# Kernel tuning notes

Hardware: AMD Instinct MI355X
Metric: run time of the kernel (lower is better)

Reference implementation:

```python
"""One inference step of a hybrid decoder trunk (parallel head groups: S5 diagonal SSM + HGRN2 gated linear recurrence, dense SwiGLU FFN).

Inputs:
  x_prompt      (BATCH, SEQ, D_MODEL)       new sequences, positions 0..SEQ-1
  x_sample      (DEC_BATCH, DEC_SEQ, D_MODEL) new tokens of running sequences at positions PAST_LEN..PAST_LEN+DEC_SEQ-1
  state_s5_re   (DEPTH, DEC_BATCH, S5_GROUPS, S5_STATE)  real part of S5 complex state
  state_s5_im   (DEPTH, DEC_BATCH, S5_GROUPS, S5_STATE)  imaginary part of S5 complex state
  state_hgrn    (DEPTH, DEC_BATCH, HG_HEADS, HG_HEAD_DIM, HG_HEAD_DIM)  HGRN2 matrix state
  + weights (leading DEPTH axis where per-layer; lb_param shared across layers)
Output tuple:
  (y_prompt (BATCH, SEQ, D_MODEL), y_sample (DEC_BATCH, DEC_SEQ, D_MODEL),
   s5_re_prompt (DEPTH, BATCH, S5_GROUPS, S5_STATE), s5_im_prompt (same), hgrn_prompt (DEPTH, BATCH, HG_HEADS, HG_HEAD_DIM, HG_HEAD_DIM),
   s5_re_sample (DEPTH, DEC_BATCH, S5_GROUPS, S5_STATE), s5_im_sample (same), hgrn_sample (DEPTH, DEC_BATCH, HG_HEADS, HG_HEAD_DIM, HG_HEAD_DIM))
"""
import math
import jax, jax.numpy as jnp
from jax import lax

D_MODEL = 1024
BATCH = 8
SEQ = 2048
DEPTH = 1
DEC_BATCH = 128
DEC_SEQ = 8

MIX_WIDTH = D_MODEL
S5_WIDTH = MIX_WIDTH // 2
S5_GROUP = 16
S5_GROUPS = S5_WIDTH // S5_GROUP
S5_STATE = 64
HG_WIDTH = MIX_WIDTH - S5_WIDTH
HG_HEAD_DIM = 128
HG_HEADS = HG_WIDTH // HG_HEAD_DIM
HG_CHUNK = 64
IN_COLS = S5_WIDTH + 4 * HG_WIDTH
D_FF = ((-(-8 * D_MODEL // 3) + 255) // 256) * 256
EPS = 1e-6
DT_MIN = 1e-3
DT_MAX = 1e-1


def rmsnorm(x, g):
    xf = x.astype(jnp.float32)
    r = xf * lax.rsqrt(jnp.mean(xf * xf, axis=-1, keepdims=True) + EPS)
    return (r * g.astype(jnp.float32)).astype(x.dtype)


def s5_discretize(a_re, a_im, log_dt, b_re, b_im):
    """Zero-order hold: Abar = exp(A dt), Bbar = (Abar - 1)/A * B (complex, as re/im pairs)."""
    f32 = jnp.float32
    a_re = a_re.astype(f32); a_im = a_im.astype(f32)
    dt = jnp.exp(log_dt.astype(f32))[:, None]
    mag = jnp.exp(a_re * dt)
    ab_re = mag * jnp.cos(a_im * dt)
    ab_im = mag * jnp.sin(a_im * dt)
    den = a_re * a_re + a_im * a_im
    nr = ab_re - 1.0
    ni = ab_im
    f_re = (nr * a_re + ni * a_im) / den
    f_im = (ni * a_re - nr * a_im) / den
    b_re = b_re.astype(f32); b_im = b_im.astype(f32)
    bb_re = f_re[..., None] * b_re - f_im[..., None] * b_im
    bb_im = f_re[..., None] * b_im + f_im[..., None] * b_re
    return ab_re, ab_im, bb_re, bb_im


def s5_combine(e1, e2):
    a1r, a1i, b1r, b1i = e1
    a2r, a2i, b2r, b2i = e2
    return (a2r * a1r - a2i * a1i,
            a2r * a1i + a2i * a1r,
            a2r * b1r - a2i * b1i + b2r,
            a2r * b1i + a2i * b1r + b2i)


def s5_mixer(u, h0_re, h0_im, a_re, a_im, log_dt, b_re, b_im, c_re, c_im, d_skip, w_glu):
    """u: (B, T, S5_WIDTH); h0: (B, G, N). Returns GLU output and final complex state."""
    f32 = jnp.float32
    B_, T, _ = u.shape
    ab_re, ab_im, bb_re, bb_im = s5_discretize(a_re, a_im, log_dt, b_re, b_im)
    uf = u.astype(f32)
    ug = uf.reshape(B_, T, S5_GROUPS, S5_GROUP)
    bu_re = jnp.einsum('btgc,gnc->btgn', ug, bb_re)
    bu_im = jnp.einsum('btgc,gnc->btgn', ug, bb_im)
    h0_re = h0_re.astype(f32); h0_im = h0_im.astype(f32)
    bu_re = bu_re.at[:, 0].add(ab_re * h0_re - ab_im * h0_im)
    bu_im = bu_im.at[:, 0].add(ab_re * h0_im + ab_im * h0_re)
    a_r = jnp.broadcast_to(ab_re, bu_re.shape)
    a_i = jnp.broadcast_to(ab_im, bu_im.shape)
    _, _, h_re, h_im = lax.associative_scan(s5_combine, (a_r, a_i, bu_re, bu_im), axis=1)
    y = (jnp.einsum('btgn,gcn->btgc', h_re, c_re.astype(f32))
         - jnp.einsum('btgn,gcn->btgc', h_im, c_im.astype(f32)))
    y = y.reshape(B_, T, S5_WIDTH) + d_skip.astype(f32) * uf
    g = jax.nn.gelu(y)
    out = g * jax.nn.sigmoid(g @ w_glu.astype(f32))
    return out.astype(u.dtype), h_re[:, -1], h_im[:, -1]


def hgrn2_mixer(q, fz, iv, og, lb, s0, g_norm):
    """q, fz, iv, og: (B, T, HG_WIDTH); lb: (HG_WIDTH,); s0: (B, H, dk, dv).
    f = lb + (1-lb) sigmoid(fz); S_t = diag(f_t) S_{t-1} + (1-f_t) outer i_t; o_t = S_t^T q_t."""
    f32 = jnp.float32
    B_, T, _ = q.shape
    f = lb + (1.0 - lb) * jax.nn.sigmoid(fz.astype(f32))
    log_f = jnp.log(f)
    k = 1.0 - f
    chunk = math.gcd(HG_CHUNK, T)
    n_chunks = T // chunk

    def to_chunks(t):
        t = t.astype(f32).reshape(B_, n_chunks, chunk, HG_HEADS, HG_HEAD_DIM)
        return t.transpose(1, 0, 3, 2, 4)

    qc, kc, vc, lc = (to_chunks(t) for t in (q, k, iv, log_f))
    causal = jnp.tril(jnp.ones((chunk, chunk), dtype=bool))[:, :, None]

    def step(S, xs):
        qb, kb, vb, lfb = xs
        G = jnp.cumsum(lfb, axis=-2)
        diff = G[..., :, None, :] - G[..., None, :, :]
        decay = jnp.where(causal, jnp.exp(jnp.where(causal, diff, 0.0)), 0.0)
        att = jnp.einsum('bhtk,bhsk,bhtsk->bhts', qb, kb, decay)
        o = (jnp.einsum('bhts,bhsv->bhtv', att, vb)
             + jnp.einsum('bhtk,bhkv->bhtv', qb * jnp.exp(G), S))
        g_last = G[..., -1:, :]
        S_new = (jnp.exp(g_last[..., 0, :])[..., None] * S
                 + jnp.einsum('bhsk,bhsv->bhkv', kb * jnp.exp(g_last - G), vb))
        return S_new, o

    S_last, o = lax.scan(step, s0.astype(f32), (qc, kc, vc, lc))
    o = o.transpose(1, 0, 3, 2, 4).reshape(B_, T, HG_HEADS, HG_HEAD_DIM)
    o = o * lax.rsqrt(jnp.mean(o * o, axis=-1, keepdims=True) + EPS) * g_norm.astype(f32)
    gate = jax.nn.silu(og.astype(f32)).reshape(B_, T, HG_HEADS, HG_HEAD_DIM)
    o = (o * gate).reshape(B_, T, HG_WIDTH)
    return o.astype(q.dtype), S_last


def trunk(x, st_re, st_im, st_hg, lb_param, norm_mix, w_in, s5_a_re, s5_a_im, s5_log_dt,
          s5_b_re, s5_b_im, s5_c_re, s5_c_im, s5_d, s5_w_glu, hg_norm, w_out,
          norm_ffn, w_gate, w_up, w_down, norm_final):
    lb_all = jnp.cumsum(jax.nn.softmax(lb_param.astype(jnp.float32), axis=0), axis=0)
    new_re, new_im, new_hg = [], [], []
    for l in range(DEPTH):
        h = rmsnorm(x, norm_mix[l])
        proj = h @ w_in[l]
        u = proj[..., :S5_WIDTH]
        q = proj[..., S5_WIDTH:S5_WIDTH + HG_WIDTH]
        fz = proj[..., S5_WIDTH + HG_WIDTH:S5_WIDTH + 2 * HG_WIDTH]
        iv = proj[..., S5_WIDTH + 2 * HG_WIDTH:S5_WIDTH + 3 * HG_WIDTH]
        og = proj[..., S5_WIDTH + 3 * HG_WIDTH:]
        y5, h_re, h_im = s5_mixer(u, st_re[l], st_im[l], s5_a_re[l], s5_a_im[l], s5_log_dt[l],
                                  s5_b_re[l], s5_b_im[l], s5_c_re[l], s5_c_im[l], s5_d[l], s5_w_glu[l])
        yh, S_hg = hgrn2_mixer(q, fz, iv, og, lb_all[l], st_hg[l], hg_norm[l])
        x = x + jnp.concatenate([y5, yh], axis=-1) @ w_out[l]
        h2 = rmsnorm(x, norm_ffn[l])
        x = x + (jax.nn.silu(h2 @ w_gate[l]) * (h2 @ w_up[l])) @ w_down[l]
        new_re.append(h_re); new_im.append(h_im); new_hg.append(S_hg)
    y = rmsnorm(x, norm_final)
    return y, jnp.stack(new_re), jnp.stack(new_im), jnp.stack(new_hg)


def setup_inputs(seed: int = 0) -> dict:
    key = jax.random.key(seed)
    ks = jax.random.split(key, 32)
    f32 = jnp.float32
    nrm = lambda k, s, sc: jax.random.normal(k, s, f32) * sc
    n_idx = jnp.arange(S5_STATE, dtype=f32)
    a_re = -0.5 * jnp.exp(nrm(ks[5], (DEPTH, S5_GROUPS, S5_STATE), 0.02))
    a_im = jnp.pi * n_idx + nrm(ks[6], (DEPTH, S5_GROUPS, S5_STATE), 0.01)
    log_dt = jax.random.uniform(ks[7], (DEPTH, S5_GROUPS), f32, math.log(DT_MIN), math.log(DT_MAX))
    return {
        "x_prompt": nrm(ks[0], (BATCH, SEQ, D_MODEL), 1.0),
        "x_sample": nrm(ks[1], (DEC_BATCH, DEC_SEQ, D_MODEL), 1.0),
        "state_s5_re": nrm(ks[2], (DEPTH, DEC_BATCH, S5_GROUPS, S5_STATE), 0.5),
        "state_s5_im": nrm(ks[3], (DEPTH, DEC_BATCH, S5_GROUPS, S5_STATE), 0.5),
        "state_hgrn": nrm(ks[4], (DEPTH, DEC_BATCH, HG_HEADS, HG_HEAD_DIM, HG_HEAD_DIM), 0.5),
        "lb_param": nrm(ks[8], (DEPTH + 1, HG_WIDTH), 0.5),
        "norm_mix": 1.0 + nrm(ks[9], (DEPTH, D_MODEL), 0.02),
        "w_in": nrm(ks[10], (DEPTH, D_MODEL, IN_COLS), D_MODEL ** -0.5),
        "s5_a_re": a_re,
        "s5_a_im": a_im,
        "s5_log_dt": log_dt,
        "s5_b_re": nrm(ks[11], (DEPTH, S5_GROUPS, S5_STATE, S5_GROUP), (2 * S5_GROUP) ** -0.5),
        "s5_b_im": nrm(ks[12], (DEPTH, S5_GROUPS, S5_STATE, S5_GROUP), (2 * S5_GROUP) ** -0.5),
        "s5_c_re": nrm(ks[13], (DEPTH, S5_GROUPS, S5_GROUP, S5_STATE), (2 * S5_STATE) ** -0.5),
        "s5_c_im": nrm(ks[14], (DEPTH, S5_GROUPS, S5_GROUP, S5_STATE), (2 * S5_STATE) ** -0.5),
        "s5_d": nrm(ks[15], (DEPTH, S5_WIDTH), 1.0),
        "s5_w_glu": nrm(ks[16], (DEPTH, S5_WIDTH, S5_WIDTH), S5_WIDTH ** -0.5),
        "hg_norm": 1.0 + nrm(ks[17], (DEPTH, HG_HEAD_DIM), 0.02),
        "w_out": nrm(ks[18], (DEPTH, MIX_WIDTH, D_MODEL), MIX_WIDTH ** -0.5),
        "norm_ffn": 1.0 + nrm(ks[19], (DEPTH, D_MODEL), 0.02),
        "w_gate": nrm(ks[20], (DEPTH, D_MODEL, D_FF), D_MODEL ** -0.5),
        "w_up": nrm(ks[21], (DEPTH, D_MODEL, D_FF), D_MODEL ** -0.5),
        "w_down": nrm(ks[22], (DEPTH, D_FF, D_MODEL), D_FF ** -0.5),
        "norm_final": 1.0 + nrm(ks[23], (D_MODEL,), 0.02),
    }


def reference(x_prompt, x_sample, state_s5_re, state_s5_im, state_hgrn, lb_param, norm_mix, w_in,
              s5_a_re, s5_a_im, s5_log_dt, s5_b_re, s5_b_im, s5_c_re, s5_c_im, s5_d, s5_w_glu,
              hg_norm, w_out, norm_ffn, w_gate, w_up, w_down, norm_final):
    f32 = jnp.float32
    bp = x_prompt.shape[0]
    zero_re = jnp.zeros((DEPTH, bp, S5_GROUPS, S5_STATE), f32)
    zero_hg = jnp.zeros((DEPTH, bp, HG_HEADS, HG_HEAD_DIM, HG_HEAD_DIM), f32)
    y_prompt, p_re, p_im, p_hg = trunk(
        x_prompt, zero_re, zero_re, zero_hg, lb_param, norm_mix, w_in, s5_a_re, s5_a_im, s5_log_dt,
        s5_b_re, s5_b_im, s5_c_re, s5_c_im, s5_d, s5_w_glu, hg_norm, w_out,
        norm_ffn, w_gate, w_up, w_down, norm_final)
    y_sample, s_re, s_im, s_hg = trunk(
        x_sample, state_s5_re, state_s5_im, state_hgrn, lb_param, norm_mix, w_in, s5_a_re, s5_a_im,
        s5_log_dt, s5_b_re, s5_b_im, s5_c_re, s5_c_im, s5_d, s5_w_glu, hg_norm, w_out,
        norm_ffn, w_gate, w_up, w_down, norm_final)
    return (y_prompt, y_sample, p_re, p_im, p_hg, s_re, s_im, s_hg)
```

## Files before the change

kernel.hip:

```cpp
#include <hip/hip_runtime.h>
#include <hip/hip_cooperative_groups.h>
#include <cstdio>
#include <cstdint>
namespace cg = cooperative_groups;
#define MK_N_LAUNCHES 1
namespace pg8 {
#define PG8_LAS __attribute__((address_space(3)))
typedef unsigned short bf16_t;
typedef short bf16x8 __attribute__((ext_vector_type(8)));
typedef float f32x4 __attribute__((ext_vector_type(4)));
typedef unsigned u32x4 __attribute__((ext_vector_type(4)));
constexpr int BM = 256, BK = 64, HALF = 128, HTB = HALF * BK * 2  , STAGE_BYTES = 8 * HTB, NXCD = 8, WGM = 8;

__host__ __device__ __forceinline__ int lds_byte(int r, int c) { const int st = (r >> 4) * 2 + (c >> 5), rr = r & 15, cc = c & 31, ob = rr * 64 + cc * 2; return st * 1024 + (ob ^ (((ob >> 9) & 1) << 5)); }
__host__ __device__ __forceinline__ void stage_rc(int b, int& R, int& C) { const int st = b / 1024, sb = b % 1024, swz = sb ^ (((sb >> 9) & 1) << 5); R = (st >> 1) * 16 + swz / 64; C = (st & 1) * 32 + (swz % 64) / 2; }
__host__ __device__ __forceinline__ int perm32(int rho) { const int n = rho >> 4, i = rho & 15; return 8 * (i >> 2) + 4 * n + (i & 3); }

struct Unit { int pm, pn; };
struct Gemm { const bf16_t* A; const bf16_t* Bt; int M, N, K; };

struct StaticOrder {
    int nM, nN, nwg, G, c;
    __host__ __device__ void init(int M, int N, int G_, int c_) { nM = M / BM; nN = N / BM; nwg = nM * nN; G = G_; c = c_; }
    __host__ __device__ bool next(int i, Unit& u) const {
// ... 112 lines not shown
        if constexpr (ALIGN_EPI) { if (wr == 1) PG8_BAR; }
    }
    PG8_WAIT_V(0);
    if constexpr (!ALIGN_EPI) { if (wr == 0) PG8_BAR; }
    PG8_BAR;
    if constexpr (Epi::AFTER_DRAIN) { E.fused(acc, cur, wr, wc, fr, fq, lds, wid, lane); S.done(cur); }
#undef PG8_SA
#undef PG8_SB
#undef PG8_STAGE
#undef PG8_LDA
#undef PG8_LDB
#undef PG8_MMA
#undef PG8_WAIT_V
#undef PG8_WAIT_L
#undef PG8_BAR
#undef PG8_SCHED
}
}

#ifndef S5_SIMPLE
#define S5_SIMPLE 0
#endif
#ifndef HG_SIMPLE
#define HG_SIMPLE 0
#endif
#ifndef REP0
#define REP0 1
#define REP1 1
#define REP2 1
#define REP3 1
#define REP4 1
#define REP6 1
#endif
#ifndef MK_N_LAUNCHES
#define MK_N_LAUNCHES 1
#endif
constexpr int DM = 1024, PB_B = 8, PB_T = 2048, SB_B = 128, SB_T = 8;
constexpr int MP = PB_B * PB_T, MS = SB_B * SB_T, MTOK = MP + MS;
constexpr int S5W = 512, S5G = 32, S5C = 16, S5N = 64;
constexpr int HGW = 512, HD = 128, HH = 4;
constexpr int INC = 2560, DFF = 2816;
constexpr float EPS = 1e-6f;
constexpr int NPH = 10;
constexpr size_t O_Y = 0, O_PRE = (size_t)MTOK * DM, O_PIM = O_PRE + 16384, O_PHG = O_PIM + 16384, O_SRE = O_PHG + 524288, O_SIM = O_SRE + 262144, O_SHG = O_SIM + 262144;
constexpr size_t MiB = 1u << 20;
constexpr size_t WS_CTL = 0, WS_WIN = 2 * MiB, WS_WGLU = 7 * MiB, WS_WOUT = 8 * MiB, WS_WGU = 10 * MiB, WS_WD = 21 * MiB;
constexpr size_t WS_XN = 27 * MiB, WS_PB = 61 * MiB, WS_FZ = 129 * MiB, WS_ACT = 61 * MiB, WS_GY = 163 * MiB, WS_OH = 180 * MiB, WS_MIX = 197 * MiB, WS_END = 234 * MiB;
constexpr int PBW = 2048;
constexpr int LDS_BYTES = 147456;
constexpr int NWAVES = 8;

#define GAS __attribute__((address_space(1)))
#define LAS __attribute__((address_space(3)))
typedef unsigned short bf16;
typedef unsigned v4u __attribute__((ext_vector_type(4)));
typedef unsigned v2u __attribute__((ext_vector_type(2)));
typedef float f32x4 __attribute__((ext_vector_type(4)));
#define LDS_WAIT() asm volatile("s_waitcnt lgkmcnt(0)" ::: "memory")
__device__ __forceinline__ unsigned f2bf(float f) { unsigned u = __builtin_bit_cast(unsigned, f); return (u + 0x7fffu + ((u >> 16) & 1u)) >> 16; }
__device__ __forceinline__ unsigned pk2(float lo, float hi) { return f2bf(lo) | (f2bf(hi) << 16); }
__device__ __forceinline__ float bf2f(unsigned short h) { return __builtin_bit_cast(float, (unsigned)h << 16); }
__device__ __forceinline__ float bflo(unsigned w) { return __builtin_bit_cast(float, w << 16); }
__device__ __forceinline__ float bfhi(unsigned w) { return __builtin_bit_cast(float, w & 0xffff0000u); }
__device__ __forceinline__ float sigmoidf_(float x) { return 1.0f / (1.0f + __expf(-x)); }
__device__ __forceinline__ float siluf_(float x) { return x / (1.0f + __expf(-x)); }
__device__ __forceinline__ float gelu_tanh(float x) { const float z = 1.5957691216057308f * (x + 0.044715f * x * x * x); return x / (1.0f + __expf(-z)); }
__device__ __forceinline__ float wave_sum(float v) {
#pragma unroll
    for (int o = 1; o < 64; o <<= 1) v += __shfl_xor(v, o);
    return v;
}

struct Args { const float* in[24]; float* out; unsigned char* ws; int ph_lo, ph_hi; };

struct Frame {
    LAS unsigned char* lds;
    int tid, lane, wave, G, bid;
    const float* in[24];
    float* out; unsigned char* ws;
};
__device__ __forceinline__ const float* xrow(const Frame& F, int m) { return m < MP ? F.in[0] + (size_t)m * DM : F.in[1] + (size_t)(m - MP) * DM; }

__device__ __forceinline__ void transpose_item(const float* W, int ldw, bf16* WT, int K, int k0, int sn0, int dn0, LAS float* scr, int lane) {
// ... 61 lines not shown
#pragma unroll
                for (int m = 0; m < 4; ++m) { bf16* rowp = PB + (size_t)(row0 + ai * HALF + m * 16) * PBW + col0;
#pragma unroll
                    for (int bj = 0; bj < 2; ++bj) { const pg8::f32x4 v0 = acc[ai][bj][m][0], v1 = acc[ai][bj][m][1]; u32x4 w; w.x = cvt_pk_bf16(v0[0], v0[1]); w.y = cvt_pk_bf16(v0[2], v0[3]); w.z = cvt_pk_bf16(v1[0], v1[1]); w.w = cvt_pk_bf16(v1[2], v1[3]);
                        *(u32x4*)(rowp + bj * HALF) = w; } }
        } else { const int col0 = (u.pn - 8) * BM + wc * 32 + 8 * fq;
#pragma unroll
            for (int ai = 0; ai < 2; ++ai)
#pragma unroll
                for (int m = 0; m < 4; ++m) { float* rowp = FZ + (size_t)(row0 + ai * HALF + m * 16) * 512 + col0;
#pragma unroll
                    for (int bj = 0; bj < 2; ++bj)
#pragma unroll
                        for (int n = 0; n < 2; ++n) *(pg8::f32x4*)(rowp + bj * HALF + 4 * n) = acc[ai][bj][m][n]; }
        }
    }
};
struct EpiGlu {
    static constexpr bool PERM = true, AFTER_DRAIN = false;
    const bf16* GY; bf16* MIX;
    __device__ __forceinline__ void operator()(const pg8::f32x4 (&acc)[2][2][4][2], const Unit& u, int wr, int wc, int fr, int fq) const {
        const int row0 = u.pm * BM + wr * 64 + fr, col0 = u.pn * BM + wc * 32 + 8 * fq;
#pragma unroll
        for (int ai = 0; ai < 2; ++ai)
#pragma unroll
            for (int m = 0; m < 4; ++m) { const size_t r = (size_t)(row0 + ai * HALF + m * 16);
#pragma unroll
                for (int bj = 0; bj < 2; ++bj) { const int col = col0 + bj * HALF; const u32x4 g = *(const u32x4*)(GY + ((size_t)(col >> 4) * MTOK + r) * 16 + (col & 15)); const pg8::f32x4 v0 = acc[ai][bj][m][0], v1 = acc[ai][bj][m][1];
                    u32x4 w; w.x = cvt_pk_bf16(bflo(g.x) * sigmoidf_(v0[0]), bfhi(g.x) * sigmoidf_(v0[1])); w.y = cvt_pk_bf16(bflo(g.y) * sigmoidf_(v0[2]), bfhi(g.y) * sigmoidf_(v0[3]));
                    w.z = cvt_pk_bf16(bflo(g.z) * sigmoidf_(v1[0]), bfhi(g.z) * sigmoidf_(v1[1])); w.w = cvt_pk_bf16(bflo(g.w) * sigmoidf_(v1[2]), bfhi(g.w) * sigmoidf_(v1[3]));
                    *(u32x4*)(MIX + r * DM + col0 + bj * HALF) = w; } }
    }
};
struct EpiOut {
    static constexpr bool PERM = false, AFTER_DRAIN = false;
    const float* xp; const float* xs; float* Y;
    __device__ __forceinline__ void operator()(const pg8::f32x4 (&acc)[2][2][4][2], const Unit& u, int wr, int wc, int fr, int fq) const {
        const int row0 = u.pm * BM + wr * 64 + fr, col0 = u.pn * BM + wc * 32 + 4 * fq;
        const float* xb = (u.pm < MP / BM) ? xp : xs - (size_t)MP * DM;
#pragma unroll
        for (int ai = 0; ai < 2; ++ai)
#pragma unroll
            for (int m = 0; m < 4; ++m) { const size_t off = (size_t)(row0 + ai * HALF + m * 16) * DM + col0;
#pragma unroll
                for (int bj = 0; bj < 2; ++bj)
#pragma unroll
                    for (int n = 0; n < 2; ++n) { const pg8::f32x4 xv = *(const pg8::f32x4*)(xb + off + bj * HALF + n * 16); *(pg8::f32x4*)(Y + off + bj * HALF + n * 16) = xv + acc[ai][bj][m][n]; } }
    }
};
struct EpiAct {
    static constexpr bool PERM = true, AFTER_DRAIN = false;
    bf16* ACT;
    __device__ __forceinline__ void operator()(const pg8::f32x4 (&acc)[2][2][4][2], const Unit& u, int wr, int wc, int fr, int fq) const {
        const int row0 = u.pm * BM + wr * 64 + fr, col0 = u.pn * HALF + wc * 32 + 8 * fq;
#pragma unroll
        for (int ai = 0; ai < 2; ++ai)
#pragma unroll
            for (int m = 0; m < 4; ++m) { const pg8::f32x4 g0 = acc[ai][0][m][0], g1 = acc[ai][0][m][1], u0 = acc[ai][1][m][0], u1 = acc[ai][1][m][1];
                u32x4 w; w.x = cvt_pk_bf16(siluf_(g0[0]) * u0[0], siluf_(g0[1]) * u0[1]); w.y = cvt_pk_bf16(siluf_(g0[2]) * u0[2], siluf_(g0[3]) * u0[3]);
                w.z = cvt_pk_bf16(siluf_(g1[0]) * u1[0], siluf_(g1[1]) * u1[1]); w.w = cvt_pk_bf16(siluf_(g1[2]) * u1[2], siluf_(g1[3]) * u1[3]);
                *(u32x4*)(ACT + (size_t)(row0 + ai * HALF + m * 16) * DFF + col0) = w; }
    }
};
struct EpiDown {
    static constexpr bool PERM = false, AFTER_DRAIN = false;
    float* Y;
    __device__ __forceinline__ void operator()(const pg8::f32x4 (&acc)[2][2][4][2], const Unit& u, int wr, int wc, int fr, int fq) const {
        const int row0 = u.pm * BM + wr * 64 + fr, col0 = u.pn * BM + wc * 32 + 4 * fq;
#pragma unroll
        for (int ai = 0; ai < 2; ++ai)
#pragma unroll
            for (int m = 0; m < 4; ++m) { const size_t off = (size_t)(row0 + ai * HALF + m * 16) * DM + col0;
#pragma unroll
                for (int bj = 0; bj < 2; ++bj)
#pragma unroll
                    for (int n = 0; n < 2; ++n) { float* p = Y + off + bj * HALF + n * 16; const pg8::f32x4 xv = *(const pg8::f32x4*)p; *(pg8::f32x4*)p = xv + acc[ai][bj][m][n]; } }
    }
};

typedef float f32x16 __attribute__((ext_vector_type(16)));
typedef short s16x8 __attribute__((ext_vector_type(8)));
constexpr size_t WS_U5 = WS_OH, WS_T5 = 231 * MiB;
constexpr size_t T5_STRIDE = 73728, T5_VG = 32768, T5_KC = 65536;
constexpr int S5_LD = 136;
__device__ __forceinline__ void s5_tables_item(Frame& F, int item) {
    const int tid = F.tid, g = item >> 3, part = item & 7;
    LAS float* Pre = (LAS float*)F.lds; LAS float* Pim = Pre + 9 * 64; LAS float* Ff = Pim + 9 * 64;
    LAS float* Cre = Ff + 128, * Cim = Cre + 1024, * Bre = Cim + 1024, * Bim = Bre + 1024;
    if (tid < 64) { const int n = tid;
        const float a_re = F.in[8][g * S5N + n], a_im = F.in[9][g * S5N + n], dt = expf(F.in[10][g]);
        const float mag = expf(a_re * dt), ab_re = mag * cosf(a_im * dt), ab_im = mag * sinf(a_im * dt);
        const float den = a_re * a_re + a_im * a_im, nr = ab_re - 1.0f, ni = ab_im;
        Ff[n] = (nr * a_re + ni * a_im) / den; Ff[64 + n] = (ni * a_re - nr * a_im) / den;
        float pr = 1.f, pi = 0.f;
#pragma unroll
        for (int j = 0; j < 9; ++j) { Pre[j * 64 + n] = pr; Pim[j * 64 + n] = pi; const float t = pr * ab_re - pi * ab_im; pi = pr * ab_im + pi * ab_re; pr = t; }
    }
    __syncthreads();
#pragma unroll
    for (int i = 0; i < 2; ++i) { const int idx = tid + 512 * i;
        { const int c = idx >> 6, n = idx & 63; Cre[c * 64 + n] = F.in[13][(size_t)(g * 16 + c) * S5N + n]; Cim[c * 64 + n] = F.in[14][(size_t)(g * 16 + c) * S5N + n]; }
        { const int n = idx >> 4, c = idx & 15; const float br = F.in[11][(size_t)(g * S5N + n) * 16 + c], bi = F.in[12][(size_t)(g * S5N + n) * 16 + c], fr = Ff[n], fi = Ff[64 + n];
          Bre[n * 16 + c] = fr * br - fi * bi; Bim[n * 16 + c] = fr * bi + fi * br; } }
    __syncthreads();
    bf16* WG = (bf16*)(F.ws + WS_T5 + (size_t)g * T5_STRIDE); bf16* VG = (bf16*)(F.ws + WS_T5 + (size_t)g * T5_STRIDE + T5_VG); bf16* KC = (bf16*)(F.ws + WS_T5 + (size_t)g * T5_STRIDE + T5_KC);
    if (tid < 256) { const int j = part, c = tid >> 4, cp = tid & 15; float acc = 0.f;
#pragma unroll 4
        for (int n = 0; n < 64; ++n) { const float cr = Cre[c * 64 + n], ci = Cim[c * 64 + n], pr = Pre[j * 64 + n], pi = Pim[j * 64 + n];
            const float xr = cr * pr - ci * pi, xi = cr * pi + ci * pr; acc += xr * Bre[n * 16 + cp] - xi * Bim[n * 16 + cp]; }
// ... 241 lines not shown
        for (int t = 0; t < 8; ++t) Vs[t * 128 + vv] = bf2f(PB[(size_t)(tok0 + t) * PBW + 1024 + h * HD + vv]);
    }
    __syncthreads();
    { const int p = tid >> 3, part = tid & 7, t = p >> 3, s = p & 7; float a = 0.f;
#pragma unroll
      for (int j = 0; j < 16; ++j) a += Qs[t * 128 + part + 8 * j] * K2[s * 128 + part + 8 * j];
      a += __shfl_xor(a, 1); a += __shfl_xor(a, 2); a += __shfl_xor(a, 4);
      if (part == 0) ATT[p] = (s <= t) ? a : 0.f; }
    float vr[8], o[8];
#pragma unroll
    for (int t = 0; t < 8; ++t) { vr[t] = Vs[t * 128 + v]; o[t] = 0.f; }
#pragma unroll
    for (int j = 0; j < 32; ++j) { const int k = 32 * kq + j; const float sv = s0[j]; float sn = DEC[k] * sv;
#pragma unroll
        for (int t = 0; t < 8; ++t) { o[t] += Qs[t * 128 + k] * sv; sn += K3[t * 128 + k] * vr[t]; }
        Sout[(size_t)k * HD + v] = sn; }
#pragma unroll
    for (int t = 0; t < 8; ++t) OP[(kq * 8 + t) * 128 + v] = o[t];
    __syncthreads();
#pragma unroll
    for (int r = 0; r < 2; ++r) { const int e = tid + 512 * r, t = e >> 7, vv = e & 127;
        float acc = (OP[(0 * 8 + t) * 128 + vv] + OP[(1 * 8 + t) * 128 + vv]) + (OP[(2 * 8 + t) * 128 + vv] + OP[(3 * 8 + t) * 128 + vv]);
#pragma unroll
        for (int s = 0; s < 8; ++s) acc += ATT[t * 8 + s] * Vs[s * 128 + vv];
        OT[t * 128 + vv] = acc; }
    __syncthreads();
    { const int t = F.wave, lane = F.lane; const float o0 = OT[t * 128 + 2 * lane], o1 = OT[t * 128 + 2 * lane + 1];
      const float rstd = 1.0f / sqrtf(wave_sum(o0 * o0 + o1 * o1) * (1.0f / HD) + EPS);
      const unsigned gw2 = *(const unsigned*)(PB + (size_t)(tok0 + t) * PBW + 1536 + h * HD + 2 * lane);
      const float g0 = F.in[17][2 * lane], g1 = F.in[17][2 * lane + 1];
      *(unsigned*)(MIX + (size_t)(tok0 + t) * DM + 512 + h * HD + 2 * lane) = pk2(o0 * rstd * g0 * siluf_(bflo(gw2)), o1 * rstd * g1 * siluf_(bfhi(gw2))); }
    __syncthreads();
}
__device__ __forceinline__ void final_norm_row(Frame& F, int m) {
    GAS f32x4* xr = (GAS f32x4*)(F.out + O_Y + (size_t)m * DM) + F.lane;
    f32x4 v[4]; float s = 0.f;
#pragma unroll
    for (int j = 0; j < 4; ++j) { v[j] = xr[64 * j]; s += (v[j].x * v[j].x + v[j].y * v[j].y) + (v[j].z * v[j].z + v[j].w * v[j].w); }
    const float rstd = 1.0f / sqrtf(wave_sum(s) * (1.0f / DM) + EPS);
#pragma unroll
    for (int j = 0; j < 4; ++j) { const f32x4 g = ((const GAS f32x4*)F.in[23])[F.lane + 64 * j]; f32x4 o; o.x = v[j].x * rstd * g.x; o.y = v[j].y * rstd * g.y; o.z = v[j].z * rstd * g.z; o.w = v[j].w * rstd * g.w; xr[64 * j] = o; }
}

typedef GAS unsigned gu32;
#define RLX_AGENT __ATOMIC_RELAXED, __HIP_MEMORY_SCOPE_AGENT
constexpr int MISC_OFF = LDS_BYTES - 512;
constexpr int CW_QUEUE = 8192;
constexpr int CW_BAR = 4096;
constexpr size_t CTL_ZERO_BYTES = 65536;
#define XB_TMO      128
#define XB_XCNT(j)  (256  + 64 * (j))
#define XB_XSUB(j)  (1280 + 64 * (j))
#define XB_XGEN(j)  (2304 + 64 * (j))
#define XB_TOP      3328
#define XB_TOPGEN   3392
#define XCD_BAR_WORDS 3456
#define XB_SPIN_CAP (1u << 18)

__device__ __forceinline__ unsigned xb_ld(unsigned* p)              { return __hip_atomic_load(p, __ATOMIC_RELAXED, __HIP_MEMORY_SCOPE_AGENT); }
__device__ __forceinline__ unsigned xb_add(unsigned* p, unsigned v) { return __hip_atomic_fetch_add(p, v, __ATOMIC_RELAXED, __HIP_MEMORY_SCOPE_AGENT); }
__device__ __forceinline__ unsigned xb_xcc_id() { return (unsigned)__builtin_amdgcn_s_getreg((3 << 11) | 20) & 0xFu; }
#define XB_SPIN(cond, bar) do { unsigned _sp = 0; while (cond) { __builtin_amdgcn_s_sleep(1); \
    if ((++_sp & 255u) == 0u) { if (xb_ld(&(bar)[XB_TMO])) break; if (_sp > XB_SPIN_CAP) { atomicAdd(&(bar)[XB_TMO], 1u); break; } } } } while (0)

struct XcdBarrier {
    unsigned* bar; unsigned x;
    volatile LAS unsigned* st;
};

__device__ __forceinline__ XcdBarrier xcd_barrier_post(unsigned* bar, volatile LAS unsigned* st) {
    XcdBarrier b; b.bar = bar; b.x = xb_xcc_id(); b.st = st;
    if (threadIdx.x == 0) (void)xb_add(&bar[XB_XCNT(b.x)], 1u);
    return b;
}
__device__ __forceinline__ void xcd_barrier_complete(unsigned* bar, unsigned x, unsigned& nloc, unsigned& nx) {
    const unsigned G = gridDim.x * gridDim.y * gridDim.z;
    unsigned sum, cnt, mine, sp = 0u;
    for (;;) {
        sum = 0u; cnt = 0u; mine = 0u;
#pragma unroll
        for (unsigned j = 0; j < 16; ++j) { const unsigned c = xb_ld(&bar[XB_XCNT(j)]); sum += c; cnt += (c > 0u) ? 1u : 0u; mine = (j == x) ? c : mine; }
        if (sum == G) break;
// ... 34 lines not shown

__global__ void __launch_bounds__(NWAVES * 64, 2) mk_fwd(Args args) {
    extern __shared__ __attribute__((aligned(16))) unsigned char lds[];
    Frame F;
    F.lds = (LAS unsigned char*)lds;
    F.tid = threadIdx.x; F.lane = F.tid & 63; F.wave = __builtin_amdgcn_readfirstlane(F.tid >> 6);
    F.G = gridDim.x; F.bid = blockIdx.x;
#pragma unroll
    for (int i = 0; i < 24; ++i) F.in[i] = args.in[i];
    F.out = args.out; F.ws = args.ws;
    const int lo = args.ph_lo, hi = args.ph_hi;
#define IN(k) (lo <= (k) && (k) < hi)
#if MK_N_LAUNCHES == 1
    volatile LAS unsigned* MISC = (volatile LAS unsigned*)(F.lds + MISC_OFF);
    if (F.tid < 32) MISC[F.tid] = 0u;
    __syncthreads();
    XcdBarrier bar = xcd_barrier_post((unsigned*)(F.ws + WS_CTL) + CW_BAR, MISC + 8);
#define SEAM(k) do { if (IN(k) && IN((k) + 1)) xcd_barrier(bar); } while (0)
#else
#define SEAM(k) do { } while (0)
#endif
    const int gw = F.bid * NWAVES + F.wave, NGW = F.G * NWAVES;
    bf16* XN = (bf16*)(F.ws + WS_XN); bf16* PB = (bf16*)(F.ws + WS_PB); float* FZ = (float*)(F.ws + WS_FZ); bf16* GY = (bf16*)(F.ws + WS_GY);
    bf16* MIX = (bf16*)(F.ws + WS_MIX); bf16* ACT = (bf16*)(F.ws + WS_ACT);

    if (IN(0)) { p0_prologue(F); } SEAM(0);
    if (IN(1)) {
        pg8::Gemm g{XN, (const bf16*)(F.ws + WS_WIN), MTOK, INC, DM}; pg8::StaticOrder S; S.init(MTOK, INC, F.G, F.bid);
        EpiIn E{PB, FZ, (bf16*)(F.ws + WS_U5)};
        pg8::gemm_phase<EpiIn, pg8::StaticOrder, true, true>(F.lds, g, S, E);
    } SEAM(1);
    if (IN(2)) {
        for (int it = F.bid; it < 256; it += F.G) s5_item(F, it);
        for (int it = F.bid; it < 1024; it += F.G) hgA_item(F, it);
        for (int it = F.bid; it < SB_B * HH; it += F.G) hgrn_sample_item(F, it);
    } SEAM(2);
    if (IN(3)) { hg_scan(F); } SEAM(3);
    if (IN(4)) {
        pg8::Gemm g{GY, (const bf16*)(F.ws + WS_WGLU), MTOK, S5W, S5W}; pg8::StaticOrder S; S.init(MTOK, S5W, F.G, F.bid);
        EpiGlu E{GY, MIX};
        pg8::gemm_phase<EpiGlu, pg8::StaticOrder, true, true, true>(F.lds, g, S, E);
        __syncthreads();
        gu32* ctr = (gu32*)(F.ws + WS_CTL) + CW_QUEUE; volatile LAS int* slot = (volatile LAS int*)(F.lds + MISC_OFF + 64);
        for (;;) { if (F.tid == 0) *slot = (int)__hip_atomic_fetch_add(ctr, 1u, RLX_AGENT); __syncthreads(); const int it = *slot; if (it >= 1024) break; hgC_item(F, it); }
    } SEAM(4);
    if (IN(5)) {
        pg8::Gemm g{MIX, (const bf16*)(F.ws + WS_WOUT), MTOK, DM, DM}; pg8::StaticOrder S; S.init(MTOK, DM, F.G, F.bid);
        EpiOut E{F.in[0], F.in[1], F.out + O_Y};
        pg8::gemm_phase<EpiOut, pg8::StaticOrder, true, true>(F.lds, g, S, E);
    } SEAM(5);
    if (IN(6)) {
        for (int m = gw; m < MTOK; m += NGW) rms_row_bf16(F.out + O_Y + (size_t)m * DM, F.in[19], XN + (size_t)m * DM, F.lane);
    } SEAM(6);
    if (IN(7)) {
        pg8::Gemm g{XN, (const bf16*)(F.ws + WS_WGU), MTOK, 2 * DFF, DM}; pg8::StaticOrder S; S.init(MTOK, 2 * DFF, F.G, F.bid);
        EpiAct E{ACT};
        pg8::gemm_phase<EpiAct, pg8::StaticOrder, true, true>(F.lds, g, S, E);
    } SEAM(7);
    if (IN(8)) {
        pg8::Gemm g{ACT, (const bf16*)(F.ws + WS_WD), MTOK, DM, DFF}; pg8::StaticOrder S; S.init(MTOK, DM, F.G, F.bid);
        EpiDown E{F.out + O_Y};
        pg8::gemm_phase<EpiDown, pg8::StaticOrder, true, true>(F.lds, g, S, E);
    } SEAM(8);
    if (IN(9)) {
        for (int m = gw; m < MTOK; m += NGW) final_norm_row(F, m);
    }
#undef IN
#undef SEAM
}

extern "C" void kernel_launch(void* const* d_in, const int* in_sizes, int n_in, void* d_out, int out_size, void* d_ws, size_t ws_size, hipStream_t stream) {
    static int grid = 0;
    if (grid == 0) {
        if (n_in != 24 || ws_size < WS_END) { fprintf(stderr, "kernel_launch: unexpected n_in %d / ws %zu\n", n_in, ws_size); grid = -1; return; }
        int dev = 0, cus = 0, per_cu = 0;
        if (hipGetDevice(&dev) != hipSuccess || hipDeviceGetAttribute(&cus, hipDeviceAttributeMultiprocessorCount, dev) != hipSuccess) { grid = -1; return; }
        if (hipFuncSetAttribute((const void*)mk_fwd, hipFuncAttributeMaxDynamicSharedMemorySize, LDS_BYTES) != hipSuccess) { fprintf(stderr, "kernel_launch: hipFuncSetAttribute failed\n"); grid = -1; return; }
        if (hipOccupancyMaxActiveBlocksPerMultiprocessor(&per_cu, (const void*)mk_fwd, NWAVES * 64, LDS_BYTES) != hipSuccess || per_cu < 1) { fprintf(stderr, "kernel_launch: occupancy query says %d\n", per_cu); per_cu = 1; }
        (void)hipGetLastError();
        grid = cus;
    }
    if (grid < 0) return;
    if (hipMemsetAsync((char*)d_ws + WS_CTL, 0, CTL_ZERO_BYTES, stream) != hipSuccess) { fprintf(stderr, "kernel_launch: memset failed\n"); return; }
    Args a{};
    for (int i = 0; i < 24; ++i) a.in[i] = (const float*)d_in[i];
    a.out = (float*)d_out; a.ws = (unsigned char*)d_ws;
#if MK_N_LAUNCHES == 1
    a.ph_lo = 0; a.ph_hi = NPH;
    void* kargs[] = {&a};
    hipError_t e = hipLaunchCooperativeKernel((const void*)mk_fwd, dim3(grid), dim3(NWAVES * 64), kargs, LDS_BYTES, stream);
    if (e != hipSuccess) fprintf(stderr, "kernel_launch: cooperative launch failed: %s (grid %d)\n", hipGetErrorString(e), grid);
#else
    for (int p = 0; p < NPH; ++p) { a.ph_lo = p; a.ph_hi = p + 1; hipLaunchKernelGGL(mk_fwd, dim3(grid), dim3(NWAVES * 64), LDS_BYTES, stream, a); }
#endif
}
```

Before: 759.2 us.

## Fuse RMSNorms into GEMM epilogues via atomic row sums, drop two phases

The mid-block RMSNorm is folded into the out-projection epilogue: it writes gain-scaled bf16 activations plus per-row sum-of-squares through atomics, and the gate/up epilogue applies the row rstd. The final norm moves into the down-projection epilogue, which waits on a per-row-block counter so all column tiles have contributed their sums before normalizing. The decode rows (1024 tokens) are split off into small 64x64 split-K MFMA tiles with their own epilogues. This removes two grid-wide phases and their barriers, at the cost of atomics, spin-waits that depend on co-residency of tiles sharing a row block, and a larger control-area memset.

```diff
diff --git a/kernel.hip b/kernel.hip
--- a/kernel.hip
+++ b/kernel.hip
@@ -168,6 +168,15 @@
 #define REP4 1
 #define REP6 1
 #endif
+#ifndef REP_S5
+#define REP_S5 1
+#endif
+#ifndef REP_HGA
+#define REP_HGA 1
+#endif
+#ifndef REP_HGC
+#define REP_HGC 1
+#endif
 #ifndef MK_N_LAUNCHES
 #define MK_N_LAUNCHES 1
 #endif
@@ -177,7 +186,7 @@
 constexpr int HGW = 512, HD = 128, HH = 4;
 constexpr int INC = 2560, DFF = 2816;
 constexpr float EPS = 1e-6f;
-constexpr int NPH = 10;
+constexpr int NPH = 8;
 constexpr size_t O_Y = 0, O_PRE = (size_t)MTOK * DM, O_PIM = O_PRE + 16384, O_PHG = O_PIM + 16384, O_SRE = O_PHG + 524288, O_SIM = O_SRE + 262144, O_SHG = O_SIM + 262144;
 constexpr size_t MiB = 1u << 20;
 constexpr size_t WS_CTL = 0, WS_WIN = 2 * MiB, WS_WGLU = 7 * MiB, WS_WOUT = 8 * MiB, WS_WGU = 10 * MiB, WS_WD = 21 * MiB;
@@ -185,6 +194,7 @@
 constexpr int PBW = 2048;
 constexpr int LDS_BYTES = 147456;
 constexpr int NWAVES = 8;
+constexpr int CW_SS1 = 16384, CW_SS2 = 36864, CW_CNT = 57344, CW_CNTS = 61440;
 
 #define GAS __attribute__((address_space(1)))
 #define LAS __attribute__((address_space(3)))
@@ -312,49 +322,85 @@
                     *(u32x4*)(MIX + r * DM + col0 + bj * HALF) = w; } }
     }
 };
+__device__ __forceinline__ float rstd_of(float ss) { return 1.0f / sqrtf(ss * (1.0f / DM) + EPS); }
+__device__ __forceinline__ float atomic_read_f32(float* p) { return __hip_atomic_fetch_add(p, 0.0f, __ATOMIC_RELAXED, __HIP_MEMORY_SCOPE_AGENT); }
+__device__ __forceinline__ void wait_count(unsigned* cnt, unsigned want) {
+    for (unsigned sp = 0; sp < (1u << 22); ++sp) { if (__hip_atomic_load(cnt, __ATOMIC_RELAXED, __HIP_MEMORY_SCOPE_AGENT) >= want) break; __builtin_amdgcn_s_sleep(2); }
+}
 struct EpiOut {
-    static constexpr bool PERM = false, AFTER_DRAIN = false;
-    const float* xp; const float* xs; float* Y;
+    static constexpr bool PERM = true, AFTER_DRAIN = false;
+    const float* xp; float* Y; bf16* XN; const float* gain; float* SS1;
     __device__ __forceinline__ void operator()(const pg8::f32x4 (&acc)[2][2][4][2], const Unit& u, int wr, int wc, int fr, int fq) const {
-        const int row0 = u.pm * BM + wr * 64 + fr, col0 = u.pn * BM + wc * 32 + 4 * fq;
-        const float* xb = (u.pm < MP / BM) ? xp : xs - (size_t)MP * DM;
+        const int row0 = u.pm * BM + wr * 64 + fr, col0 = u.pn * BM + wc * 32 + 8 * fq;
+        pg8::f32x4 gn[2][2];
+#pragma unroll
+        for (int bj = 0; bj < 2; ++bj)
+#pragma unroll
+            for (int n = 0; n < 2; ++n) gn[bj][n] = *(const pg8::f32x4*)(gain + col0 + bj * HALF + 4 * n);
 #pragma unroll
         for (int ai = 0; ai < 2; ++ai)
 #pragma unroll
-            for (int m = 0; m < 4; ++m) { const size_t off = (size_t)(row0 + ai * HALF + m * 16) * DM + col0;
-#pragma unroll
-                for (int bj = 0; bj < 2; ++bj)
-#pragma unroll
-                    for (int n = 0; n < 2; ++n) { const pg8::f32x4 xv = *(const pg8::f32x4*)(xb + off + bj * HALF + n * 16); *(pg8::f32x4*)(Y + off + bj * HALF + n * 16) = xv + acc[ai][bj][m][n]; } }
+            for (int m = 0; m < 4; ++m) { const int row = row0 + ai * HALF + m * 16; const size_t off = (size_t)row * DM + col0; float ss = 0.f;
+#pragma unroll
+                for (int bj = 0; bj < 2; ++bj) { const pg8::f32x4 x0 = *(const pg8::f32x4*)(xp + off + bj * HALF) + acc[ai][bj][m][0], x1 = *(const pg8::f32x4*)(xp + off + bj * HALF + 4) + acc[ai][bj][m][1];
+                    *(pg8::f32x4*)(Y + off + bj * HALF) = x0; *(pg8::f32x4*)(Y + off + bj * HALF + 4) = x1;
+                    ss += (x0[0] * x0[0] + x0[1] * x0[1]) + (x0[2] * x0[2] + x0[3] * x0[3]) + (x1[0] * x1[0] + x1[1] * x1[1]) + (x1[2] * x1[2] + x1[3] * x1[3]);
+                    const pg8::f32x4 h0 = x0 * gn[bj][0], h1 = x1 * gn[bj][1]; u32x4 w; w.x = cvt_pk_bf16(h0[0], h0[1]); w.y = cvt_pk_bf16(h0[2], h0[3]); w.z = cvt_pk_bf16(h1[0], h1[1]); w.w = cvt_pk_bf16(h1[2], h1[3]);
+                    *(u32x4*)(XN + off + bj * HALF) = w; }
+                ss += __shfl_xor(ss, 16); ss += __shfl_xor(ss, 32);
+                if (fq == 0) __hip_atomic_fetch_add(SS1 + row, ss, __ATOMIC_RELAXED, __HIP_MEMORY_SCOPE_AGENT); }
     }
 };
 struct EpiAct {
     static constexpr bool PERM = true, AFTER_DRAIN = false;
-    bf16* ACT;
+    bf16* ACT; const float* SS1;
     __device__ __forceinline__ void operator()(const pg8::f32x4 (&acc)[2][2][4][2], const Unit& u, int wr, int wc, int fr, int fq) const {
         const int row0 = u.pm * BM + wr * 64 + fr, col0 = u.pn * HALF + wc * 32 + 8 * fq;
 #pragma unroll
         for (int ai = 0; ai < 2; ++ai)
 #pragma unroll
-            for (int m = 0; m < 4; ++m) { const pg8::f32x4 g0 = acc[ai][0][m][0], g1 = acc[ai][0][m][1], u0 = acc[ai][1][m][0], u1 = acc[ai][1][m][1];
+            for (int m = 0; m < 4; ++m) { const int row = row0 + ai * HALF + m * 16; const float rs = rstd_of(SS1[row]);
+                const pg8::f32x4 g0 = acc[ai][0][m][0] * rs, g1 = acc[ai][0][m][1] * rs, u0 = acc[ai][1][m][0] * rs, u1 = acc[ai][1][m][1] * rs;
                 u32x4 w; w.x = cvt_pk_bf16(siluf_(g0[0]) * u0[0], siluf_(g0[1]) * u0[1]); w.y = cvt_pk_bf16(siluf_(g0[2]) * u0[2], siluf_(g0[3]) * u0[3]);
                 w.z = cvt_pk_bf16(siluf_(g1[0]) * u1[0], siluf_(g1[1]) * u1[1]); w.w = cvt_pk_bf16(siluf_(g1[2]) * u1[2], siluf_(g1[3]) * u1[3]);
-                *(u32x4*)(ACT + (size_t)(row0 + ai * HALF + m * 16) * DFF + col0) = w; }
+                *(u32x4*)(ACT + (size_t)row * DFF + col0) = w; }
     }
 };
 struct EpiDown {
-    static constexpr bool PERM = false, AFTER_DRAIN = false;
-    float* Y;
-    __device__ __forceinline__ void operator()(const pg8::f32x4 (&acc)[2][2][4][2], const Unit& u, int wr, int wc, int fr, int fq) const {
-        const int row0 = u.pm * BM + wr * 64 + fr, col0 = u.pn * BM + wc * 32 + 4 * fq;
+    static constexpr bool PERM = true, AFTER_DRAIN = false;
+    float* Y; const float* gain; float* SS2; unsigned* cnt;
+    __device__ __forceinline__ void operator()(pg8::f32x4 (&acc)[2][2][4][2], const Unit& u, int wr, int wc, int fr, int fq) const {
+        const int row0 = u.pm * BM + wr * 64 + fr, col0 = u.pn * BM + wc * 32 + 8 * fq;
 #pragma unroll
         for (int ai = 0; ai < 2; ++ai)
 #pragma unroll
+            for (int m = 0; m < 4; ++m) { const int row = row0 + ai * HALF + m * 16; const size_t off = (size_t)row * DM + col0; float ss = 0.f;
+#pragma unroll
+                for (int bj = 0; bj < 2; ++bj) { const pg8::f32x4 x0 = *(const pg8::f32x4*)(Y + off + bj * HALF) + acc[ai][bj][m][0], x1 = *(const pg8::f32x4*)(Y + off + bj * HALF + 4) + acc[ai][bj][m][1];
+                    acc[ai][bj][m][0] = x0; acc[ai][bj][m][1] = x1;
+                    ss += (x0[0] * x0[0] + x0[1] * x0[1]) + (x0[2] * x0[2] + x0[3] * x0[3]) + (x1[0] * x1[0] + x1[1] * x1[1]) + (x1[2] * x1[2] + x1[3] * x1[3]); }
+                ss += __shfl_xor(ss, 16); ss += __shfl_xor(ss, 32);
+                if (fq == 0) __hip_atomic_fetch_add(SS2 + row, ss, __ATOMIC_RELAXED, __HIP_MEMORY_SCOPE_AGENT); }
+        asm volatile("s_waitcnt vmcnt(0)" ::: "memory");
+        unsigned* c = cnt + 64 * u.pm;
+        if (threadIdx.x % 64 == 0) __hip_atomic_fetch_add(c, 1u, __ATOMIC_RELAXED, __HIP_MEMORY_SCOPE_AGENT);
+        wait_count(c, 32u);
+        pg8::f32x4 gn[2][2];
+#pragma unroll
+        for (int bj = 0; bj < 2; ++bj)
+#pragma unroll
+            for (int n = 0; n < 2; ++n) gn[bj][n] = *(const pg8::f32x4*)(gain + col0 + bj * HALF + 4 * n);
+        float rs[2][4];
+#pragma unroll
+        for (int ai = 0; ai < 2; ++ai)
+#pragma unroll
+            for (int m = 0; m < 4; ++m) { float s = 0.f; if (fq == 0) s = atomic_read_f32(SS2 + row0 + ai * HALF + m * 16); rs[ai][m] = rstd_of(__shfl(s, fr)); }
+#pragma unroll
+        for (int ai = 0; ai < 2; ++ai)
+#pragma unroll
             for (int m = 0; m < 4; ++m) { const size_t off = (size_t)(row0 + ai * HALF + m * 16) * DM + col0;
 #pragma unroll
-                for (int bj = 0; bj < 2; ++bj)
-#pragma unroll
-                    for (int n = 0; n < 2; ++n) { float* p = Y + off + bj * HALF + n * 16; const pg8::f32x4 xv = *(const pg8::f32x4*)p; *(pg8::f32x4*)p = xv + acc[ai][bj][m][n]; } }
+                for (int bj = 0; bj < 2; ++bj) { *(pg8::f32x4*)(Y + off + bj * HALF) = acc[ai][bj][m][0] * rs[ai][m] * gn[bj][0]; *(pg8::f32x4*)(Y + off + bj * HALF + 4) = acc[ai][bj][m][1] * rs[ai][m] * gn[bj][1]; } }
     }
 };
 
@@ -662,22 +708,80 @@
       *(unsigned*)(MIX + (size_t)(tok0 + t) * DM + 512 + h * HD + 2 * lane) = pk2(o0 * rstd * g0 * siluf_(bflo(gw2)), o1 * rstd * g1 * siluf_(bfhi(gw2))); }
     __syncthreads();
 }
-__device__ __forceinline__ void final_norm_row(Frame& F, int m) {
-    GAS f32x4* xr = (GAS f32x4*)(F.out + O_Y + (size_t)m * DM) + F.lane;
-    f32x4 v[4]; float s = 0.f;
-#pragma unroll
-    for (int j = 0; j < 4; ++j) { v[j] = xr[64 * j]; s += (v[j].x * v[j].x + v[j].y * v[j].y) + (v[j].z * v[j].z + v[j].w * v[j].w); }
-    const float rstd = 1.0f / sqrtf(wave_sum(s) * (1.0f / DM) + EPS);
-#pragma unroll
-    for (int j = 0; j < 4; ++j) { const f32x4 g = ((const GAS f32x4*)F.in[23])[F.lane + 64 * j]; f32x4 o; o.x = v[j].x * rstd * g.x; o.y = v[j].y * rstd * g.y; o.z = v[j].z * rstd * g.z; o.w = v[j].w * rstd * g.w; xr[64 * j] = o; }
-}
-
+constexpr int SG_LD = 68;
+template <int KSTEPS  >
+__device__ __forceinline__ void small_gemm_tile(Frame& F, const bf16* A, int lda, const bf16* Bt, int K, int r0, int c0, float (&v)[8]) {
+    const int lane = F.lane, wave = F.wave, fr = lane & 15, fq = lane >> 4;
+    f32x4v acc[4][4];
+#pragma unroll
+    for (int a = 0; a < 4; ++a)
+#pragma unroll
+        for (int b = 0; b < 4; ++b) acc[a][b] = (f32x4v){0.f, 0.f, 0.f, 0.f};
+    const bf16* ap = A + (size_t)(r0 + fr) * lda + wave * (KSTEPS * 32) + 8 * fq;
+    const bf16* bp = Bt + (size_t)(c0 + fr) * K + wave * (KSTEPS * 32) + 8 * fq;
+#pragma unroll 2
+    for (int ks = 0; ks < KSTEPS; ++ks) {
+        s16x8 af[4], bf[4];
+#pragma unroll
+        for (int i = 0; i < 4; ++i) { af[i] = *(const s16x8*)(ap + (size_t)(16 * i) * lda + 32 * ks); bf[i] = *(const s16x8*)(bp + (size_t)(16 * i) * K + 32 * ks); }
+#pragma unroll
+        for (int a = 0; a < 4; ++a)
+#pragma unroll
+            for (int b = 0; b < 4; ++b) acc[a][b] = __builtin_amdgcn_mfma_f32_16x16x32_bf16(bf[b], af[a], acc[a][b], 0, 0, 0);
+    }
+    LAS float* part = (LAS float*)F.lds + wave * (64 * SG_LD);
+#pragma unroll
+    for (int a = 0; a < 4; ++a)
+#pragma unroll
+        for (int b = 0; b < 4; ++b) *(LAS f32x4v*)(part + (16 * a + fr) * SG_LD + 16 * b + 4 * fq) = acc[a][b];
+    __syncthreads();
+    { const int row = F.tid >> 3, cg8 = (F.tid & 7) * 8; const LAS float* p = (const LAS float*)F.lds + row * SG_LD + cg8;
+      f32x4v s0 = {0.f, 0.f, 0.f, 0.f}, s1 = {0.f, 0.f, 0.f, 0.f};
+#pragma unroll
+      for (int w = 0; w < 8; ++w) { s0 += *(const LAS f32x4v*)(p + w * (64 * SG_LD)); s1 += *(const LAS f32x4v*)(p + w * (64 * SG_LD) + 4); }
+      v[0] = s0[0]; v[1] = s0[1]; v[2] = s0[2]; v[3] = s0[3]; v[4] = s1[0]; v[5] = s1[1]; v[6] = s1[2]; v[7] = s1[3]; }
+    __syncthreads();
+}
+
+__device__ __forceinline__ void outproj_sample_tile(Frame& F, int tile) {
+    const int rm = tile >> 4, cn = tile & 15; float v[8];
+    small_gemm_tile<4>(F, (const bf16*)(F.ws + WS_MIX), DM, (const bf16*)(F.ws + WS_WOUT), DM, MP + 64 * rm, 64 * cn, v);
+    const int row = MP + 64 * rm + (F.tid >> 3), col = 64 * cn + 8 * (F.tid & 7); const size_t off = (size_t)row * DM + col;
+    const float* xs = F.in[1] + (size_t)(row - MP) * DM + col; float* Y = F.out + O_Y; bf16* XN = (bf16*)(F.ws + WS_XN); float* SS1 = (float*)(F.ws + WS_CTL) + CW_SS1;
+    const f32x4v xa = *(const f32x4v*)xs, xb = *(const f32x4v*)(xs + 4), ga = *(const f32x4v*)(F.in[19] + col), gb = *(const f32x4v*)(F.in[19] + col + 4);
+    const f32x4v x0 = {xa[0] + v[0], xa[1] + v[1], xa[2] + v[2], xa[3] + v[3]}, x1 = {xb[0] + v[4], xb[1] + v[5], xb[2] + v[6], xb[3] + v[7]};
+    *(f32x4v*)(Y + off) = x0; *(f32x4v*)(Y + off + 4) = x1;
+    v4u w; w.x = pk2(x0[0] * ga[0], x0[1] * ga[1]); w.y = pk2(x0[2] * ga[2], x0[3] * ga[3]); w.z = pk2(x1[0] * gb[0], x1[1] * gb[1]); w.w = pk2(x1[2] * gb[2], x1[3] * gb[3]);
+    *(v4u*)(XN + off) = w;
+    float ss = (x0[0] * x0[0] + x0[1] * x0[1]) + (x0[2] * x0[2] + x0[3] * x0[3]) + (x1[0] * x1[0] + x1[1] * x1[1]) + (x1[2] * x1[2] + x1[3] * x1[3]);
+    ss += __shfl_xor(ss, 1); ss += __shfl_xor(ss, 2); ss += __shfl_xor(ss, 4);
+    if ((F.tid & 7) == 0) __hip_atomic_fetch_add(SS1 + row, ss, __ATOMIC_RELAXED, __HIP_MEMORY_SCOPE_AGENT);
+}
+__device__ __forceinline__ void down_sample_tile(Frame& F, int tile) {
+    const int rm = tile >> 4, cn = tile & 15; float v[8];
+    small_gemm_tile<11>(F, (const bf16*)(F.ws + WS_ACT), DFF, (const bf16*)(F.ws + WS_WD), DFF, MP + 64 * rm, 64 * cn, v);
+    const int row = MP + 64 * rm + (F.tid >> 3), col = 64 * cn + 8 * (F.tid & 7); const size_t off = (size_t)row * DM + col;
+    float* Y = F.out + O_Y; float* SS2 = (float*)(F.ws + WS_CTL) + CW_SS2; unsigned* cnt = (unsigned*)(F.ws + WS_CTL) + CW_CNTS + 64 * rm;
+    const f32x4v xa = *(const f32x4v*)(Y + off), xb = *(const f32x4v*)(Y + off + 4), ga = *(const f32x4v*)(F.in[23] + col), gb = *(const f32x4v*)(F.in[23] + col + 4);
+    const f32x4v x0 = {xa[0] + v[0], xa[1] + v[1], xa[2] + v[2], xa[3] + v[3]}, x1 = {xb[0] + v[4], xb[1] + v[5], xb[2] + v[6], xb[3] + v[7]};
+    float ss = (x0[0] * x0[0] + x0[1] * x0[1]) + (x0[2] * x0[2] + x0[3] * x0[3]) + (x1[0] * x1[0] + x1[1] * x1[1]) + (x1[2] * x1[2] + x1[3] * x1[3]);
+    ss += __shfl_xor(ss, 1); ss += __shfl_xor(ss, 2); ss += __shfl_xor(ss, 4);
+    if ((F.tid & 7) == 0) __hip_atomic_fetch_add(SS2 + row, ss, __ATOMIC_RELAXED, __HIP_MEMORY_SCOPE_AGENT);
+    asm volatile("s_waitcnt vmcnt(0)" ::: "memory");
+    __syncthreads();
+    if (F.tid == 0) { __hip_atomic_fetch_add(cnt, 1u, __ATOMIC_RELAXED, __HIP_MEMORY_SCOPE_AGENT); wait_count(cnt, 16u); }
+    __syncthreads();
+    float s = 0.f; if ((F.tid & 7) == 0) s = atomic_read_f32(SS2 + row);
+    const float rs = rstd_of(__shfl(s, F.lane & ~7));
+    *(f32x4v*)(Y + off) = (f32x4v){x0[0] * rs * ga[0], x0[1] * rs * ga[1], x0[2] * rs * ga[2], x0[3] * rs * ga[3]};
+    *(f32x4v*)(Y + off + 4) = (f32x4v){x1[0] * rs * gb[0], x1[1] * rs * gb[1], x1[2] * rs * gb[2], x1[3] * rs * gb[3]};
+}
 typedef GAS unsigned gu32;
 #define RLX_AGENT __ATOMIC_RELAXED, __HIP_MEMORY_SCOPE_AGENT
 constexpr int MISC_OFF = LDS_BYTES - 512;
 constexpr int CW_QUEUE = 8192;
 constexpr int CW_BAR = 4096;
-constexpr size_t CTL_ZERO_BYTES = 65536;
+constexpr size_t CTL_ZERO_BYTES = 262144;
 #define XB_TMO      128
 #define XB_XCNT(j)  (256  + 64 * (j))
 #define XB_XSUB(j)  (1280 + 64 * (j))
@@ -778,7 +882,13 @@
     } SEAM(1);
     if (IN(2)) {
         for (int it = F.bid; it < 256; it += F.G) s5_item(F, it);
+#if REP_S5 == 2
+        for (int it = F.bid; it < 256; it += F.G) s5_item(F, it);
+#endif
         for (int it = F.bid; it < 1024; it += F.G) hgA_item(F, it);
+#if REP_HGA == 2
+        for (int it = F.bid; it < 1024; it += F.G) hgA_item(F, it);
+#endif
         for (int it = F.bid; it < SB_B * HH; it += F.G) hgrn_sample_item(F, it);
     } SEAM(2);
     if (IN(3)) { hg_scan(F); } SEAM(3);
@@ -789,27 +899,29 @@
         __syncthreads();
         gu32* ctr = (gu32*)(F.ws + WS_CTL) + CW_QUEUE; volatile LAS int* slot = (volatile LAS int*)(F.lds + MISC_OFF + 64);
         for (;;) { if (F.tid == 0) *slot = (int)__hip_atomic_fetch_add(ctr, 1u, RLX_AGENT); __syncthreads(); const int it = *slot; if (it >= 1024) break; hgC_item(F, it); }
+#if REP_HGC == 2
+        __syncthreads();
+        for (;;) { if (F.tid == 0) *slot = (int)__hip_atomic_fetch_add(ctr + 64, 1u, RLX_AGENT); __syncthreads(); const int it = *slot; if (it >= 1024) break; hgC_item(F, it); }
+#endif
     } SEAM(4);
     if (IN(5)) {
-        pg8::Gemm g{MIX, (const bf16*)(F.ws + WS_WOUT), MTOK, DM, DM}; pg8::StaticOrder S; S.init(MTOK, DM, F.G, F.bid);
-        EpiOut E{F.in[0], F.in[1], F.out + O_Y};
+        pg8::Gemm g{MIX, (const bf16*)(F.ws + WS_WOUT), MP, DM, DM}; pg8::StaticOrder S; S.init(MP, DM, F.G, F.bid);
+        EpiOut E{F.in[0], F.out + O_Y, XN, F.in[19], (float*)(F.ws + WS_CTL) + CW_SS1};
         pg8::gemm_phase<EpiOut, pg8::StaticOrder, true, true>(F.lds, g, S, E);
+        __syncthreads();
+        for (int it = F.bid; it < 256; it += F.G) outproj_sample_tile(F, it);
     } SEAM(5);
     if (IN(6)) {
-        for (int m = gw; m < MTOK; m += NGW) rms_row_bf16(F.out + O_Y + (size_t)m * DM, F.in[19], XN + (size_t)m * DM, F.lane);
+        pg8::Gemm g{XN, (const bf16*)(F.ws + WS_WGU), MTOK, 2 * DFF, DM}; pg8::StaticOrder S; S.init(MTOK, 2 * DFF, F.G, F.bid);
+        EpiAct E{ACT, (const float*)(F.ws + WS_CTL) + CW_SS1};
+        pg8::gemm_phase<EpiAct, pg8::StaticOrder, true, true>(F.lds, g, S, E);
     } SEAM(6);
     if (IN(7)) {
-        pg8::Gemm g{XN, (const bf16*)(F.ws + WS_WGU), MTOK, 2 * DFF, DM}; pg8::StaticOrder S; S.init(MTOK, 2 * DFF, F.G, F.bid);
-        EpiAct E{ACT};
-        pg8::gemm_phase<EpiAct, pg8::StaticOrder, true, true>(F.lds, g, S, E);
-    } SEAM(7);
-    if (IN(8)) {
-        pg8::Gemm g{ACT, (const bf16*)(F.ws + WS_WD), MTOK, DM, DFF}; pg8::StaticOrder S; S.init(MTOK, DM, F.G, F.bid);
-        EpiDown E{F.out + O_Y};
+        pg8::Gemm g{ACT, (const bf16*)(F.ws + WS_WD), MP, DM, DFF}; pg8::StaticOrder S; S.init(MP, DM, F.G, F.bid);
+        EpiDown E{F.out + O_Y, F.in[23], (float*)(F.ws + WS_CTL) + CW_SS2, (unsigned*)(F.ws + WS_CTL) + CW_CNT};
         pg8::gemm_phase<EpiDown, pg8::StaticOrder, true, true>(F.lds, g, S, E);
-    } SEAM(8);
-    if (IN(9)) {
-        for (int m = gw; m < MTOK; m += NGW) final_norm_row(F, m);
+        __syncthreads();
+        for (int it = F.bid; it < 256; it += F.G) down_sample_tile(F, it);
     }
 #undef IN
 #undef SEAM
```

Result: faster. 676.9 us (-10.8%).
